# Kernel tuning notes

Measured on AMD Instinct MI355X. Metric: run time of the kernel, lower is better.

## Reference

```python
import math
import jax, jax.numpy as jnp
from jax import lax

D_MODEL = 2048
BATCH = 2
SEQ = 8192
DEPTH = 4

HEAD_DIM = 64
Q_CHUNK = 128
A_CONFIGS = ((128, 1), (512, 4), (2048, 16))
N_A_GROUPS = len(A_CONFIGS)
A_HEADS_PER_GROUP = 4
A_HEADS = N_A_GROUPS * A_HEADS_PER_GROUP
A_BLOCK = 128
B_HEADS = 8
MOBA_BLOCK = 256
MOBA_TOPK = 3
C_KV_HEADS = 3
C_GROUP = 4
C_HEADS = C_KV_HEADS * C_GROUP
CMP_STRIDE = 16
CMP_LEN = 2 * CMP_STRIDE
CMP_HIDDEN = 128
SLC_BLOCK = 64
SLC_TOPN = 16
WIN = 512
FORCE_SCORE = 1e9
N_HEADS = A_HEADS + B_HEADS + C_HEADS
MIX_WIDTH = N_HEADS * HEAD_DIM
A_WIDTH = 3 * A_HEADS * HEAD_DIM
B_WIDTH = 3 * B_HEADS * HEAD_DIM
C_Q_WIDTH = C_HEADS * HEAD_DIM
C_KV_WIDTH = 6 * C_KV_HEADS * HEAD_DIM
C_GATE_WIDTH = 3 * C_HEADS
IN_WIDTH = A_WIDTH + B_WIDTH + C_Q_WIDTH + C_KV_WIDTH + C_GATE_WIDTH
D_FF = 5632
CONV_WIDTH = 3
N_BUCKETS = 32
T5_MAX_DIST = 2048
EPS = 1e-6
NEG = -1e30
Q_SCALE = HEAD_DIM ** -0.5


def rmsnorm(x, g):
    x32 = x.astype(jnp.float32)
    y = x32 * lax.rsqrt(jnp.mean(x32 * x32, axis=-1, keepdims=True) + EPS)
    return (y * g.astype(jnp.float32)).astype(x.dtype)


def t5_bucket(dist):
    n = jnp.maximum(dist, 0)
    max_exact = N_BUCKETS // 2
    nf = jnp.maximum(n, 1).astype(jnp.float32)
    large = max_exact + (jnp.log(nf / max_exact) / math.log(T5_MAX_DIST / max_exact)
                         * (N_BUCKETS - max_exact)).astype(jnp.int32)
    large = jnp.minimum(large, N_BUCKETS - 1)
    return jnp.where(n < max_exact, n, large)


def masked_softmax(s, mask):
    s32 = jnp.where(mask, s.astype(jnp.float32), NEG)
    m = jnp.max(s32, axis=-1, keepdims=True)
    e = jnp.where(mask, jnp.exp(s32 - m), 0.0)
    den = jnp.sum(e, axis=-1, keepdims=True)
    p = e / jnp.maximum(den, 1e-30)
    lse = m[..., 0] + jnp.log(jnp.maximum(den[..., 0], 1e-30))
    return p, lse


def dilated_group(q, k, v, window, dilation, tbl):
    B, S, H, dh = q.shape
    L = S // dilation
    nq = -(-L // A_BLOCK)
    Lp = nq * A_BLOCK
    nback = window // dilation

    def to_class(t):
        t = t.reshape(B, L, dilation, H, dh).transpose(0, 2, 3, 1, 4)
        return jnp.pad(t, ((0, 0), (0, 0), (0, 0), (0, Lp - L), (0, 0)))

    def band(t):
        tp = jnp.pad(t, ((0, 0), (0, 0), (0, 0), (A_BLOCK, 0), (0, 0)))
        prev = tp[:, :, :, :Lp].reshape(B, dilation, H, nq, A_BLOCK, dh)
        cur = t.reshape(B, dilation, H, nq, A_BLOCK, dh)
        return jnp.concatenate([prev, cur], axis=4)

    qb = to_class(q).reshape(B, dilation, H, nq, A_BLOCK, dh)
    kb = band(to_class(k))
    vb = band(to_class(v))
    a = jnp.arange(A_BLOCK)[:, None]
    bk = jnp.arange(2 * A_BLOCK)[None, :]
    rel = a + A_BLOCK - bk
    key_idx = jnp.arange(nq)[:, None, None] * A_BLOCK - A_BLOCK + bk[None]
    mask = (rel >= 0)[None] & (rel <= nback)[None] & (key_idx >= 0)
    bias = tbl[:, t5_bucket(rel * dilation)]
    s = jnp.einsum('bdhnqe,bdhnke->bdhnqk', qb, kb) + bias[:, None]
    p, lse = masked_softmax(s, mask)
    o = jnp.einsum('bdhnqk,bdhnke->bdhnqe', p.astype(v.dtype), vb)
    o = o.reshape(B, dilation, H, Lp, dh)[:, :, :, :L].transpose(0, 3, 1, 2, 4).reshape(B, S, H, dh)
    lse = lse.reshape(B, dilation, H, Lp)[:, :, :, :L].transpose(0, 3, 1, 2).reshape(B, S, H)
    return o, lse


def dilated_mixer(pA, tbl_a):
    B, S = pA.shape[:2]
    outs, lses = [], []
    for g, (w, d) in enumerate(A_CONFIGS):
        o, lse = dilated_group(pA[:, :, g, 0] * Q_SCALE, pA[:, :, g, 1], pA[:, :, g, 2], w, d,
                               tbl_a[g * A_HEADS_PER_GROUP:(g + 1) * A_HEADS_PER_GROUP])
        outs.append(o)
        lses.append(lse)
    alpha = jax.nn.softmax(jnp.stack(lses, axis=2), axis=2)
    o = jnp.stack(outs, axis=2) * alpha[..., None].astype(outs[0].dtype)
    return o.reshape(B, S, A_HEADS * HEAD_DIM)


def moba_mixer(q, k, v, tbl):
    B, S, H, dh = q.shape
    q, k, v = (t.transpose(0, 2, 1, 3) for t in (q, k, v))
    nb = -(-S // MOBA_BLOCK)
    Sp = nb * MOBA_BLOCK
    kp = jnp.pad(k, ((0, 0), (0, 0), (0, Sp - S), (0, 0)))
    vp = jnp.pad(v, ((0, 0), (0, 0), (0, Sp - S), (0, 0)))
    kb = kp.reshape(B, H, nb, MOBA_BLOCK, dh)
    vb = vp.reshape(B, H, nb, MOBA_BLOCK, dh)
    kmean = jnp.mean(kb.astype(jnp.float32), axis=3).astype(k.dtype)
    topk = min(MOBA_TOPK, nb)
    ar_b = jnp.arange(B)[:, None, None, None]
    ar_h = jnp.arange(H)[None, :, None, None]
    blk_off = jnp.arange(MOBA_BLOCK)

    def chunk(c):
        start = c * Q_CHUNK
        t = start + jnp.arange(Q_CHUNK)
        ob = start // MOBA_BLOCK
        qc = lax.dynamic_slice_in_dim(q, start, Q_CHUNK, axis=2)
        gate = jnp.einsum('bhqe,bhne->bhqn', qc, kmean).astype(jnp.float32)
        past = jnp.arange(nb) < ob
        gate = jnp.where(past, gate, NEG)
        _, idx = lax.top_k(gate, topk)
        sel_ok = idx < ob
        ks = kb[ar_b, ar_h, idx].reshape(B, H, Q_CHUNK, topk * MOBA_BLOCK, dh)
        vs = vb[ar_b, ar_h, idx].reshape(B, H, Q_CHUNK, topk * MOBA_BLOCK, dh)
        pos_s = (idx[..., None] * MOBA_BLOCK + blk_off).reshape(B, H, Q_CHUNK, topk * MOBA_BLOCK)
        mask_s = jnp.repeat(sel_ok, MOBA_BLOCK, axis=-1)
        ko = lax.dynamic_slice_in_dim(kp, ob * MOBA_BLOCK, MOBA_BLOCK, axis=2)
        vo = lax.dynamic_slice_in_dim(vp, ob * MOBA_BLOCK, MOBA_BLOCK, axis=2)
        pos_o = ob * MOBA_BLOCK + blk_off
        mask_o = jnp.broadcast_to(pos_o[None, :] <= t[:, None], (B, H, Q_CHUNK, MOBA_BLOCK))
        s_s = (jnp.einsum('bhqe,bhqke->bhqk', qc, ks)
               + tbl[ar_h, t5_bucket(t[None, None, :, None] - pos_s)])
        s_o = (jnp.einsum('bhqe,bhke->bhqk', qc, ko)
               + tbl[:, t5_bucket(t[:, None] - pos_o[None, :])][None])
        p, _ = masked_softmax(jnp.concatenate([s_s, s_o], -1), jnp.concatenate([mask_s, mask_o], -1))
        p = p.astype(v.dtype)
        n_sel = topk * MOBA_BLOCK
        return (jnp.einsum('bhqk,bhqke->bhqe', p[..., :n_sel], vs)
                + jnp.einsum('bhqk,bhke->bhqe', p[..., n_sel:], vo))

    outs = lax.map(chunk, jnp.arange(S // Q_CHUNK))
    return outs.transpose(1, 0, 3, 2, 4).reshape(B, S, H * dh)


def nsa_mixer(q, kvC, gates, cmp_w1, cmp_w2, cmp_pe, tbl):
    B, S, _, dh = q.shape
    KV, G = C_KV_HEADS, C_GROUP
    q = q.reshape(B, S, KV, G, dh).transpose(0, 2, 3, 1, 4)
    k_cmp, v_cmp, k_slc, v_slc, k_win, v_win = (kvC[:, :, i].transpose(0, 2, 1, 3) for i in range(6))
    gates = gates.reshape(B, S, KV, G, 3).transpose(0, 2, 3, 1, 4)
    n_cmp = S // CMP_STRIDE - 1
    n_slc = S // SLC_BLOCK
    n_sel = min(SLC_TOPN, n_slc)

    def compress(t, w1, w2, pe):
        sub = t.reshape(B, KV, S // CMP_STRIDE, CMP_STRIDE, dh)
        blocks = jnp.concatenate([sub[:, :, :-1], sub[:, :, 1:]], axis=3) + pe
        return jax.nn.gelu(blocks.reshape(B, KV, n_cmp, CMP_LEN * dh) @ w1) @ w2

    kc = compress(k_cmp, cmp_w1[0], cmp_w2[0], cmp_pe[0])
    vc = compress(v_cmp, cmp_w1[1], cmp_w2[1], cmp_pe[1])
    cmp_end = jnp.arange(n_cmp) * CMP_STRIDE + CMP_LEN - 1
    ci = jnp.arange(n_cmp)[:, None] * CMP_STRIDE
    sj = jnp.arange(n_slc)[None, :] * SLC_BLOCK
    overlap = ((ci < sj + SLC_BLOCK) & (ci + CMP_LEN > sj)).astype(jnp.float32)
    ksb = k_slc.reshape(B, KV, n_slc, SLC_BLOCK, dh)
    vsb = v_slc.reshape(B, KV, n_slc, SLC_BLOCK, dh)
    kwp = jnp.pad(k_win, ((0, 0), (0, 0), (WIN, 0), (0, 0)))
    vwp = jnp.pad(v_win, ((0, 0), (0, 0), (WIN, 0), (0, 0)))
    tbl_kgn = tbl.reshape(KV, G, N_BUCKETS)
    tbl_kng = tbl_kgn.transpose(0, 2, 1)
    ar_b = jnp.arange(B)[:, None, None, None]
    ar_kv = jnp.arange(KV)[None, :, None, None]
    slc_off = jnp.arange(SLC_BLOCK)
    jj = jnp.arange(n_slc)[None, :]

    def chunk(c):
        start = c * Q_CHUNK
        t = start + jnp.arange(Q_CHUNK)
        qc = lax.dynamic_slice_in_dim(q, start, Q_CHUNK, axis=3)
        s_c = jnp.einsum('bkgqe,bkne->bkgqn', qc, kc)
        p_c, _ = masked_softmax(s_c, cmp_end[None, :] <= t[:, None])
        o_c = jnp.einsum('bkgqn,bkne->bkgqe', p_c.astype(v_cmp.dtype), vc)
        imp = jnp.einsum('bkgqn,nj->bkqj', p_c, overlap)
        own = (t // SLC_BLOCK)[:, None]
        valid = jj <= own
        forced = (jj == 0) | (jj == own) | (jj == own - 1)
        score = jnp.where(valid, jnp.where(forced, FORCE_SCORE, imp), -1.0)
        _, idx = lax.top_k(score, n_sel)
        ks = ksb[ar_b, ar_kv, idx].reshape(B, KV, Q_CHUNK, n_sel * SLC_BLOCK, dh)
        vs = vsb[ar_b, ar_kv, idx].reshape(B, KV, Q_CHUNK, n_sel * SLC_BLOCK, dh)
        pos = (idx[..., None] * SLC_BLOCK + slc_off).reshape(B, KV, Q_CHUNK, n_sel * SLC_BLOCK)
        dist = t[None, None, :, None] - pos
        bias_s = tbl_kng[ar_kv, t5_bucket(dist)].transpose(0, 1, 4, 2, 3)
        s_s = jnp.einsum('bkgqe,bkqse->bkgqs', qc, ks) + bias_s
        p_s, _ = masked_softmax(s_s, (dist >= 0)[:, :, None])
        o_s = jnp.einsum('bkgqs,bkqse->bkgqe', p_s.astype(v_slc.dtype), vs)
        kw = lax.dynamic_slice_in_dim(kwp, start, Q_CHUNK + WIN, axis=2)
        vw = lax.dynamic_slice_in_dim(vwp, start, Q_CHUNK + WIN, axis=2)
        pos_w = start - WIN + jnp.arange(Q_CHUNK + WIN)
        dist_w = t[:, None] - pos_w[None, :]
        mask_w = (dist_w >= 0) & (dist_w < WIN) & (pos_w[None, :] >= 0)
        s_w = jnp.einsum('bkgqe,bkse->bkgqs', qc, kw) + tbl_kgn[:, :, t5_bucket(dist_w)]
        p_w, _ = masked_softmax(s_w, mask_w)
        o_w = jnp.einsum('bkgqs,bkse->bkgqe', p_w.astype(v_win.dtype), vw)
        g = lax.dynamic_slice_in_dim(gates, start, Q_CHUNK, axis=3).astype(o_c.dtype)
        return g[..., 0:1] * o_c + g[..., 1:2] * o_s + g[..., 2:3] * o_w

    outs = lax.map(chunk, jnp.arange(S // Q_CHUNK))
    return outs.transpose(1, 0, 4, 2, 3, 5).reshape(B, S, C_HEADS * dh)


def conv_ffn(h, w_up, conv_w, conv_b, w_down):
# ... rest of the reference not shown
```

## Files before the change

### kernel.hip

```cpp
#include <hip/hip_runtime.h>
#include <hip/hip_cooperative_groups.h>
#include <cstdio>
#include <cstdint>
namespace cg = cooperative_groups;
namespace pg8 {
#define PG8_LAS __attribute__((address_space(3)))
typedef unsigned short bf16_t;
typedef short bf16x8 __attribute__((ext_vector_type(8)));
typedef float f32x4 __attribute__((ext_vector_type(4)));
typedef unsigned u32x4 __attribute__((ext_vector_type(4)));
constexpr int BM = 256, BK = 64, HALF = 128, HTB = HALF * BK * 2  , STAGE_BYTES = 8 * HTB, NXCD = 8, WGM = 8;

__host__ __device__ __forceinline__ int lds_byte(int r, int c) { const int st = (r >> 4) * 2 + (c >> 5), rr = r & 15, cc = c & 31, ob = rr * 64 + cc * 2; return st * 1024 + (ob ^ (((ob >> 9) & 1) << 5)); }
__host__ __device__ __forceinline__ void stage_rc(int b, int& R, int& C) { const int st = b / 1024, sb = b % 1024, swz = sb ^ (((sb >> 9) & 1) << 5); R = (st >> 1) * 16 + swz / 64; C = (st & 1) * 32 + (swz % 64) / 2; }
__host__ __device__ __forceinline__ int perm32(int rho) { const int n = rho >> 4, i = rho & 15; return 8 * (i >> 2) + 4 * n + (i & 3); }

struct Unit { int pm, pn; };
struct Gemm { const bf16_t* A; const bf16_t* Bt; int M, N, K; };

struct StaticOrder {
    int nM, nN, nwg, G, c;
    __host__ __device__ void init(int M, int N, int G_, int c_) { nM = M / BM; nN = N / BM; nwg = nM * nN; G = G_; c = c_; }
    __host__ __device__ bool next(int i, Unit& u) const {
        const long L = (long)i * G + c; if (L >= nwg) return false;
// ... 31 lines not shown
        for (int j = 0; j < 2; ++j) { float sm = 0.f;
#pragma unroll
            for (int i = 0; i < 8; ++i) sm += (t[j][i][0] + t[j][i][1]) + (t[j][i][2] + t[j][i][3]);
            rsv[j] = 1.0f / sqrtf(sm * (1.0f / 2048.0f) + 1e-6f); }
        const int row0 = rbase + fr; const int col0 = u.pn * BM + wc * 32 + 8 * fq;
#pragma unroll
        for (int ai = 0; ai < 2; ++ai)
#pragma unroll
            for (int m = 0; m < 4; ++m) { const int q = ai * 64 + m * 16 + fr; const float v0 = __shfl(rsv[0], q >> 1), v1 = __shfl(rsv[1], q >> 1); const float rs = (q & 1) ? v1 : v0;
                bf16_t* rowp = O + (size_t)(row0 + ai * HALF + m * 16) * ldc + col0;
#pragma unroll
                for (int bj = 0; bj < 2; ++bj) { const f32x4 v0_ = acc[ai][bj][m][0] * rs, v1_ = acc[ai][bj][m][1] * rs; u32x4 w;
                    w.x = cvt_pk_bf16(v0_[0], v0_[1]); w.y = cvt_pk_bf16(v0_[2], v0_[3]); w.z = cvt_pk_bf16(v1_[0], v1_[1]); w.w = cvt_pk_bf16(v1_[2], v1_[3]);
                    *(u32x4*)(rowp + bj * HALF) = w; } }
    }
};
struct EpiResid {
    static constexpr bool PERM = false, AFTER_DRAIN = false;
    const float* base; float* X; bf16_t* XB; float* ssp;
    __device__ __forceinline__ void operator()(const f32x4 (&acc)[2][2][4][2], const Unit& u, int wr, int wc, int fr, int fq) const {
        typedef unsigned u32x2v __attribute__((ext_vector_type(2)));
        const int row0 = u.pm * BM + wr * 64 + fr; const int col0 = u.pn * BM + wc * 32 + 4 * fq;
#pragma unroll
        for (int ai = 0; ai < 2; ++ai)
#pragma unroll
            for (int m = 0; m < 4; ++m) { const int row = row0 + ai * HALF + m * 16; const size_t off = (size_t)row * 2048 + col0; float ss = 0.f;
#pragma unroll
                for (int bj = 0; bj < 2; ++bj)
#pragma unroll
                    for (int n = 0; n < 2; ++n) { const size_t o2 = off + bj * HALF + n * 16; const f32x4 v = *(const f32x4*)(base + o2) + acc[ai][bj][m][n];
                        *(f32x4*)(X + o2) = v; u32x2v w; w.x = cvt_pk_bf16(v[0], v[1]); w.y = cvt_pk_bf16(v[2], v[3]); *(u32x2v*)(XB + o2) = w;
                        ss += (v[0] * v[0] + v[1] * v[1]) + (v[2] * v[2] + v[3] * v[3]); }
                ss += __shfl_xor(ss, 16); ss += __shfl_xor(ss, 32);
                if (fq == 0) ssp[(size_t)row * 32 + u.pn * 4 + wc] = ss;
                asm volatile("" ::: "memory"); }
    }
};
template <class Epi, class Sched, bool ALIGN_EPI = false, bool SP2 = false>
__device__ __forceinline__ void gemm_phase(PG8_LAS unsigned char* lds, const Gemm g, const Sched& S, const Epi& E, const int wid_in) {
    int lane_; asm volatile("v_mbcnt_lo_u32_b32 %0, -1, 0\n\tv_mbcnt_hi_u32_b32 %0, -1, %0" : "=v"(lane_)); const int wid = wid_in, lane = lane_, tid = wid * 64 + lane, wr = wid >> 2, wc = wid & 3, fr = lane & 15, fq = lane >> 4;
    const int K = g.K, nt = K / BK;
    unsigned voffA[2], voffB[2];
#pragma unroll
    for (int i = 0; i < 2; ++i) { int R, C; stage_rc(tid * 16 + i * 8192, R, C); const int Rb = Epi::PERM ? ((R & ~31) + perm32(R & 31)) : R;
        voffA[i] = (unsigned)(R * K + C) * 2u; voffB[i] = (unsigned)(Rb * K + C) * 2u; }
    const size_t kstep = (size_t)(BK * 2);
    const size_t hstep = (size_t)HALF * K * 2;
    const size_t tstep = 2 * hstep;
    const unsigned ldsw = (unsigned)wid * 1024u;
    const int aoff = lds_byte(wr * 64 + fr, fq * 8), boff = lds_byte(wc * 32 + fr, fq * 8);
#define PG8_SA(b, h) (((b) * 2 + (h)) * HTB)
#define PG8_SB(b, h) ((4 + (b) * 2 + (h)) * HTB)
#define PG8_STAGE(bufoff, gbase, voff) do { _Pragma("unroll") for (int _i = 0; _i < 2; ++_i) \
        __builtin_amdgcn_global_load_lds((const unsigned*)((const char*)(gbase) + (voff)[_i]), (PG8_LAS unsigned*)(lds + (bufoff) + ldsw + _i * 8192), 16, 0, 0); } while (0)
#define PG8_LDA(dst, b, h) do { _Pragma("unroll") for (int m = 0; m < 4; ++m) _Pragma("unroll") for (int k = 0; k < 2; ++k) dst[m][k] = *(const PG8_LAS bf16x8*)(lds + PG8_SA(b, h) + aoff + m * 2048 + k * 1024); } while (0)
#define PG8_LDB(dst, b, h) do { _Pragma("unroll") for (int n = 0; n < 2; ++n) _Pragma("unroll") for (int k = 0; k < 2; ++k) dst[n][k] = *(const PG8_LAS bf16x8*)(lds + PG8_SB(b, h) + boff + n * 2048 + k * 1024); } while (0)
#define PG8_MMA(ai, bj, At, Bt) do { __builtin_amdgcn_s_setprio(1); _Pragma("unroll") for (int m = 0; m < 4; ++m) _Pragma("unroll") for (int n = 0; n < 2; ++n) _Pragma("unroll") for (int k = 0; k < 2; ++k) \
        acc[ai][bj][m][n] = __builtin_amdgcn_mfma_f32_16x16x32_bf16(Bt[n][k], At[m][k], acc[ai][bj][m][n], 0, 0, 0); __builtin_amdgcn_s_setprio(0); } while (0)
// ... 166 lines not shown
__device__ __forceinline__ float fexp2(float x) { return __builtin_amdgcn_exp2f(x); }
__device__ __forceinline__ int lane_id_opaque() { int l_; asm volatile("v_mbcnt_lo_u32_b32 %0, -1, 0\n\tv_mbcnt_hi_u32_b32 %0, -1, %0" : "=v"(l_)); return l_; }
#define LDS_BARRIER() do { asm volatile("s_waitcnt lgkmcnt(0)" ::: "memory"); __builtin_amdgcn_s_barrier(); asm volatile("" ::: "memory"); } while (0)
__device__ __forceinline__ void lds_wait() { asm volatile("s_waitcnt lgkmcnt(0)" ::: "memory"); }
__device__ __forceinline__ s16x4 tr_read(const LAS unsigned char* p) { return __builtin_bit_cast(s16x4, __builtin_amdgcn_ds_read_tr16_b64_v4i16((LAS s16x4*)p)); }
__device__ __forceinline__ f32x4 mfma16(bf16x8 a, bf16x8 b, f32x4 c) { return __builtin_amdgcn_mfma_f32_16x16x32_bf16(a, b, c, 0, 0, 0); }

__device__ __forceinline__ int t5_bucket(int n) {
    if (n < 16) return n < 0 ? 0 : n;
    int b = 16;
    b += n >= 22; b += n >= 30; b += n >= 40; b += n >= 54; b += n >= 73; b += n >= 99; b += n >= 134; b += n >= 182;
    b += n >= 246; b += n >= 332; b += n >= 450; b += n >= 609; b += n >= 825; b += n >= 1117; b += n >= 1513;
    return b;
}
__device__ __forceinline__ bool is_qcol(int n) { return (n < 2304) ? ((n % 768) < 256) : ((n < 2816) || (n >= 3840 && n < 4608)); }

template <int MODE>
__device__ __forceinline__ void p0_item(const float* W, int K, int Nsrc, bf16_t* WT, const float* kscale, LAS float* scr, int kb, int nb, int lane) {
    const int k0 = 64 * kb, n0 = 32 * nb;
    const int nd = n0 + (lane & 31);
    int sc = nd; float cs = 1.f; bool ok = true;
    if (MODE == 0) { ok = nd < INW; if (is_qcol(nd)) cs = 0.125f; }
    if (MODE == 2) { const int pn = nd >> 8, r = nd & 255; sc = (r >= 128 ? DFF : 0) + 128 * pn + (r & 127); }
#pragma unroll 8
    for (int i = 0; i < 32; ++i) { const int kk = 2 * i + (lane >> 5); float v = 0.f;
        if (ok) { v = W[(size_t)(k0 + kk) * Nsrc + sc] * cs; if (MODE != 1) v *= kscale[k0 + kk]; }
        scr[kk * 33 + (lane & 31)] = v; }
    lds_wait();
    const int c = lane & 7;
#pragma unroll
    for (int j = 0; j < 4; ++j) { const int n = (lane >> 3) + 8 * j; const LAS float* s = scr + (8 * c) * 33 + n;
        u32x4 o; o.x = cvtpk(s[0 * 33], s[1 * 33]); o.y = cvtpk(s[2 * 33], s[3 * 33]); o.z = cvtpk(s[4 * 33], s[5 * 33]); o.w = cvtpk(s[6 * 33], s[7 * 33]);
        *(u32x4*)(WT + (size_t)(n0 + n) * K + k0 + 8 * c) = o; }
    lds_wait();
}

__device__ __forceinline__ void p0_prologue(const Params& P, LAS unsigned char* lds, int tid, int lane, int wave) {
    unsigned char* ws = P.ws;
    LAS float* scr = (LAS float*)(lds + wave * 16384);
    const int G = gridDim.x, gw = blockIdx.x * NWAVES + wave, NGW = G * NWAVES;
    constexpr int I_IN = 32 * (INP / 32), I_OUT = 32 * 64, I_UP = 32 * (UPW / 32), I_DN = (DFF / 64) * 64, I_W1 = 2 * 32 * 4, I_W2 = 2 * 2 * 2;
    constexpr int I_LAYER = I_IN + I_OUT + I_UP + I_DN + I_W1 + I_W2;
    for (int it = gw; it < DEPTH * I_LAYER; it += NGW) {
        const int l = it / I_LAYER; int r = it % I_LAYER;
        if (r < I_IN) { p0_item<0>(P.w_in + (size_t)l * DM * INW, DM, INW, (bf16_t*)(ws + WS_WIN + l * SZ_WIN), P.norm_attn + l * DM, scr, r / (INP / 32), r % (INP / 32), lane); continue; } r -= I_IN;
        if (r < I_OUT) { p0_item<1>(P.w_out + (size_t)l * DM * DM, DM, DM, (bf16_t*)(ws + WS_WOUT + l * SZ_WOUT), nullptr, scr, r / 64, r % 64, lane); continue; } r -= I_OUT;
        if (r < I_UP) { p0_item<2>(P.w_up + (size_t)l * DM * UPW, DM, UPW, (bf16_t*)(ws + WS_WUP + l * SZ_WUP), P.norm_mlp + l * DM, scr, r / (UPW / 32), r % (UPW / 32), lane); continue; } r -= I_UP;
        if (r < I_DN) { p0_item<1>(P.w_down + (size_t)l * DFF * DM, DFF, DM, (bf16_t*)(ws + WS_WDN + l * SZ_WDN), nullptr, scr, r / 64, r % 64, lane); continue; } r -= I_DN;
        if (r < I_W1) { const int i = r / 128, rr = r % 128; p0_item<1>(P.cmp_w1 + (size_t)(l * 2 + i) * 2048 * 128, 2048, 128, (bf16_t*)(ws + WS_W1T) + (size_t)(l * 2 + i) * 128 * 2048, nullptr, scr, rr / 4, rr % 4, lane); continue; } r -= I_W1;
        { const int i = r / 4, rr = r % 4; p0_item<1>(P.cmp_w2 + (size_t)(l * 2 + i) * 128 * 64, 128, 64, (bf16_t*)(ws + WS_W2T) + (size_t)(l * 2 + i) * 64 * 128, nullptr, scr, rr / 2, rr % 2, lane); }
// ... 8 lines not shown
        if (lane < 32) ((float*)(ws + WS_SSP))[(size_t)m * 32 + lane] = (lane == 0) ? s : 0.f;
    }
    for (int i = blockIdx.x * NTHREADS + tid; i < 32 * LUTN; i += G * NTHREADS) { const int h = i / LUTN, n = i % LUTN; ((float*)(ws + WS_GLUT))[i] = P.rel[h * 32 + t5_bucket(n)] * LOG2E; }
    if (blockIdx.x < DEPTH * 2) {
        __syncthreads();
        const int li = blockIdx.x, kp = tid >> 7, hid = tid & 127; const float* pe = P.cmp_pe + (size_t)li * 2048; const float* w1 = P.cmp_w1 + (size_t)li * 2048 * 128;
        float s = 0.f;
#pragma unroll 8
        for (int k = kp * 512; k < kp * 512 + 512; ++k) s += pe[k] * w1[(size_t)k * 128 + hid];
        LAS float* red = (LAS float*)lds; red[tid] = s; __syncthreads();
        if (tid < 128) ((float*)(ws + WS_CPE))[li * 128 + tid] = (red[tid] + red[tid + 128]) + (red[tid + 256] + red[tid + 384]);
        __syncthreads();
    }
}

struct Src { const bf16_t* kb; const bf16_t* vb; int stride; int dil; int roff; };

template <int QG, int MODE>
__device__ __forceinline__ void flash_tile(LAS unsigned char* lds, const int buf, const int k0, const int tag, const int dil, const bf16x8 (&qf)[QG][2], f32x4 (&o)[QG][4], float (&m)[QG], float (&l)[QG],
                                           const int qc, const int qcw_min, const int qcw_max, const int maxrel, const LAS unsigned* selp, const LAS unsigned* wunp,
                                           const float (&invl)[QG], LAS float* impw, const bool imp_acc, const LAS float* lut, float& carryB, const int lane) {
    const int g = lane >> 4, i16 = lane & 15;
    bool skip = (k0 > qcw_max) || (maxrel != 0x7fffffff && k0 + 63 < qcw_min - maxrel);
    if (tag >= 0) { const unsigned w = wunp[tag >> 5]; if (!((w >> (tag & 31)) & 1u)) skip = true; }
    if (MODE & 4) skip = false;
    if (!skip) {
        const LAS unsigned char* Ks = lds + (buf ? L_K1 : L_K0);
        const LAS unsigned char* Vs = lds + (buf ? L_V1 : L_V0);
        bool allowed = true;
        if (tag >= 0) { const unsigned w = selp[tag >> 5]; allowed = ((w >> (tag & 31)) & 1u) != 0u; }
        float impA[4] = {0.f, 0.f, 0.f, 0.f}, impB[4] = {0.f, 0.f, 0.f, 0.f};
        const int dl_ = qcw_min - (k0 + 63), dh_ = qcw_max - k0;
        bool uni = (k0 >= 0) && (dl_ >= 0) && (maxrel == 0x7fffffff || dh_ <= maxrel);
        if (MODE & 1) uni = uni && (t5_bucket(dl_ * dil) == t5_bucket(dh_ * dil));
        const unsigned uni_di = (unsigned)(dl_ * dil) < (unsigned)(LUTN - 1) ? (unsigned)(dl_ * dil) : (unsigned)(LUTN - 1);
#pragma unroll
        for (int qg = 0; qg < QG; ++qg) {
            bf16x8 kf[4][2];
#pragma unroll
            for (int kt = 0; kt < 4; ++kt)
#pragma unroll
                for (int ks = 0; ks < 2; ++ks) kf[kt][ks] = *(const LAS bf16x8*)(Ks + (16 * kt + i16) * KP + ks * 64 + g * 16);
            __builtin_amdgcn_sched_barrier(0);
            f32x4 s[4];
#pragma unroll
            for (int kt = 0; kt < 4; ++kt) { s[kt] = (f32x4){0.f, 0.f, 0.f, 0.f};
#pragma unroll
                for (int ks = 0; ks < 2; ++ks) s[kt] = mfma16(kf[kt][ks], qf[qg][ks], s[kt]); }
            bf16x8 vfr[4][2];
            if (!(MODE & 2)) {
#pragma unroll
                for (int dt = 0; dt < 4; ++dt)
#pragma unroll
                    for (int s2 = 0; s2 < 2; ++s2) { const LAS unsigned char* vp = Vs + (32 * s2 + 4 * g + (i16 >> 2)) * KP + (16 * dt + 4 * (i16 & 3)) * 2;
                        const s16x4 lo = tr_read(vp), hi = tr_read(vp + 16 * KP);
                        vfr[dt][s2] = (bf16x8){lo[0], lo[1], lo[2], lo[3], hi[0], hi[1], hi[2], hi[3]}; }
            }
// ... 50 lines not shown
            }
            if (QG > 1) asm volatile("" ::: "memory");
        }
        if (MODE & 4) {
            const int srcl = (lane + 48) & 63;
#pragma unroll
            for (int kt = 0; kt < 4; ++kt) { const float pb = (kt == 0) ? carryB : impB[kt == 0 ? 0 : kt - 1];
                const float x0 = __shfl(pb, srcl), x1 = __shfl(impB[kt], srcl); const float add = (g == 0) ? x0 : x1;
                const int J = 4 * ((k0 >> 4) + kt) + g; const float prevv = imp_acc ? impw[i16 * 128 + J] : 0.f; impw[i16 * 128 + J] = prevv + impA[kt] + add; }
            carryB = impB[3];
        }
    }
}

template <int QG, int MODE>
__device__ __forceinline__ void flash_run(LAS unsigned char* lds, const Src S, const int ntiles, const bf16x8 (&qf)[QG][2], f32x4 (&o)[QG][4], float (&m)[QG], float (&l)[QG],
                                          const int qc, const int qcw_min, const int qcw_max, const int maxrel, const LAS unsigned* selp, const LAS unsigned* wunp,
                                          const float (&invl)[QG], LAS float* impw, const bool imp_acc, const int lutslot, const int lane, const int tid) {
    const LAS int* tl = (const LAS int*)(lds + L_TL);
    const LAS float* lut = (const LAS float*)(lds + L_LUT) + lutslot * LUTN;
    const int srow = tid >> 3, sch = tid & 7;
    u32x4 kr0 = {0, 0, 0, 0}, vr0 = {0, 0, 0, 0}, kr1 = {0, 0, 0, 0}, vr1 = {0, 0, 0, 0};
    float carryB = 0.f;
#define FL_ISSUE(i, KR, VR) do { int c_ = tl[2 * (i)] + srow; c_ = c_ < 0 ? 0 : c_; const size_t off_ = (size_t)(c_ * S.dil + S.roff) * S.stride + sch * 8; \
        KR = *(const u32x4*)(S.kb + off_); if (!(MODE & 2)) VR = *(const u32x4*)(S.vb + off_); } while (0)
#define FL_COMMIT(b, KR, VR) do { *(LAS u32x4*)(lds + ((b) ? L_K1 : L_K0) + srow * KP + sch * 16) = KR; if (!(MODE & 2)) *(LAS u32x4*)(lds + ((b) ? L_V1 : L_V0) + srow * KP + sch * 16) = VR; } while (0)
#define FL_TILE(i, b) flash_tile<QG, MODE>(lds, b, tl[2 * (i)], tl[2 * (i) + 1], S.dil, qf, o, m, l, qc, qcw_min, qcw_max, maxrel, selp, wunp, invl, impw, imp_acc, lut, carryB, lane)
    LDS_BARRIER();
    if (ntiles > 0) { FL_ISSUE(0, kr0, vr0); if (ntiles > 1) FL_ISSUE(1, kr1, vr1); FL_COMMIT(0, kr0, vr0); }
    LDS_BARRIER();
    for (int i = 0; i < ntiles; i += 2) {
        if (i + 2 < ntiles) FL_ISSUE(i + 2, kr0, vr0);
        FL_TILE(i, 0);
        if (i + 1 < ntiles) FL_COMMIT(1, kr1, vr1);
        LDS_BARRIER();
        if (i + 1 >= ntiles) break;
        if (i + 3 < ntiles) FL_ISSUE(i + 3, kr1, vr1);
        FL_TILE(i + 1, 1);
        if (i + 2 < ntiles) FL_COMMIT(0, kr0, vr0);
        LDS_BARRIER();
    }
#undef FL_ISSUE
#undef FL_COMMIT
#undef FL_TILE
}

template <int QG> __device__ __forceinline__ void flash_init(f32x4 (&o)[QG][4], float (&m)[QG], float (&l)[QG]) {
#pragma unroll
    for (int q = 0; q < QG; ++q) { m[q] = -1e30f; l[q] = 0.f;
#pragma unroll
        for (int d = 0; d < 4; ++d) o[q][d] = (f32x4){0.f, 0.f, 0.f, 0.f}; }
}
__device__ __forceinline__ void load_lut(LAS unsigned char* lds, const float* glut, int head, int slot, int tid) {
    LAS float* lut = (LAS float*)(lds + L_LUT) + slot * LUTN; const float* src = glut + (size_t)head * LUTN;
    for (int i = tid; i < LUTN; i += NTHREADS) lut[i] = src[i];
}
__device__ __forceinline__ int next_unit(unsigned* ctr, LAS unsigned char* lds, int tid) {
    LAS int* slot = (LAS int*)(lds + L_MISC);
    __syncthreads();
    if (tid == 0) *slot = (int)atomicAdd(ctr, 1u);
    __syncthreads();
    return *slot;
}

__device__ __forceinline__ void unit_mixA(const Params& P, LAS unsigned char* lds, int uid, int tid, int lane, int wave) {
    unsigned char* ws = P.ws; const bf16_t* proj = (const bf16_t*)(ws + WS_PROJ);
    const int b = uid / 768; int rem = uid % 768; const int gi = rem / 256; rem %= 256; const int hs = rem / 64, idx = rem % 64;
    const int d = gi == 0 ? 1 : (gi == 1 ? 4 : 16); const int rc = idx % d, nb = idx / d;
    const int g = lane >> 4, i16 = lane & 15;
    load_lut(lds, (const float*)(ws + WS_GLUT), gi * 4 + hs, 0, tid);
    const int ntiles = nb == 0 ? 2 : 4;
    if (tid < 4) { LAS int* tl = (LAS int*)(lds + L_TL); const int i = tid + (nb == 0 ? 2 : 0); if (i < 4) { tl[2 * tid] = nb * 128 - 128 + 64 * i; tl[2 * tid + 1] = -1; } }
    const int qi = nb * 128 + 16 * wave + i16; const int tok = qi * d + rc; const size_t row = (size_t)b * SEQ + tok;
    const int colq = A_OFF + gi * 768 + hs * 64;
    bf16x8 qf[1][2];
#pragma unroll
    for (int ks = 0; ks < 2; ++ks) qf[0][ks] = *(const bf16x8*)(proj + row * INP + colq + ks * 32 + g * 8);
    f32x4 o[1][4]; float m[1], l[1]; flash_init<1>(o, m, l);
    const float il[1] = {0.f};
    Src S{proj + (size_t)b * SEQ * INP + colq + 256, proj + (size_t)b * SEQ * INP + colq + 512, INP, d, rc};
    flash_run<1, 1>(lds, S, ntiles, qf, o, m, l, qi, nb * 128 + 16 * wave, nb * 128 + 16 * wave + 15, 128, nullptr, nullptr, il, nullptr, false, 0, lane, tid);
    const float inv = l[0] > 0.f ? 1.f / l[0] : 0.f;
    bf16_t* O = (bf16_t*)(ws + WS_O) + row * 2048 + gi * 256 + hs * 64;
#pragma unroll
    for (int dt = 0; dt < 4; ++dt) { u32x2 w; w.x = cvtpk(o[0][dt][0] * inv, o[0][dt][1] * inv); w.y = cvtpk(o[0][dt][2] * inv, o[0][dt][3] * inv); *(u32x2*)(O + 16 * dt + 4 * g) = w; }
    if (g == 0) ((float*)(ws + WS_LSE))[row * 12 + gi * 4 + hs] = (m[0] + __log2f(fmaxf(l[0], 1e-30f))) * LN2;
}

__device__ __forceinline__ void unit_moba(const Params& P, LAS unsigned char* lds, int b, int h, int c, int tid, int lane, int wave) {
    unsigned char* ws = P.ws; const bf16_t* proj = (const bf16_t*)(ws + WS_PROJ);
    const int g = lane >> 4, i16 = lane & 15;
    const int t0 = c * 128, ob = t0 >> 8;
    load_lut(lds, (const float*)(ws + WS_GLUT), 12 + h, 0, tid);
    LAS float* km = (LAS float*)(lds + L_IMP);
    { const float* src = (const float*)(ws + WS_KMEAN) + (size_t)(b * 8 + h) * 2048; for (int i = tid; i < 2048; i += NTHREADS) km[i] = src[i]; }
    LAS unsigned* misc = (LAS unsigned*)(lds + L_MISC);
    if (tid == 0) misc[1] = 0u;
    __syncthreads();
    const int tok = t0 + 16 * wave + i16; const size_t row = (size_t)b * SEQ + tok;
    const int colq = B_OFF + h * 64;
    bf16x8 qf[1][2];
#pragma unroll
    for (int ks = 0; ks < 2; ++ks) qf[0][ks] = *(const bf16x8*)(proj + row * INP + colq + ks * 32 + g * 8);
    unsigned sel = 0u;
    if (ob > 0) {
        float gt[8];
#pragma unroll
        for (int k = 0; k < 8; ++k) gt[k] = 0.f;
#pragma unroll 1
        for (int dc = 0; dc < 8; ++dc) { const u32x4 qw = *(const u32x4*)(proj + row * INP + colq + dc * 8);
            const float q0 = bflo(qw.x), q1 = bfhi(qw.x), q2 = bflo(qw.y), q3 = bfhi(qw.y), q4 = bflo(qw.z), q5 = bfhi(qw.z), q6 = bflo(qw.w), q7 = bfhi(qw.w);
#pragma unroll
            for (int k = 0; k < 8; ++k) { const LAS f32x4* kr = (const LAS f32x4*)(km + (8 * g + k) * 64 + dc * 8); const f32x4 a = kr[0], bq = kr[1];
                gt[k] += (q0 * a[0] + q1 * a[1]) + (q2 * a[2] + q3 * a[3]) + (q4 * bq[0] + q5 * bq[1]) + (q6 * bq[2] + q7 * bq[3]); } }
#pragma unroll
        for (int k = 0; k < 8; ++k) if (8 * g + k >= ob) gt[k] = -INFINITY;
#pragma unroll
        for (int it = 0; it < 3; ++it) {
// ... 20 lines not shown
    for (int w8 = 0; w8 < 8; ++w8) um |= ((const LAS unsigned*)(lds + L_WUN))[w8 * 4];
    if (tid == 0) { LAS int* tl = (LAS int*)(lds + L_TL); int n = 0;
        for (int blk = 0; blk < ob; ++blk) if ((um >> blk) & 1u) for (int s4 = 0; s4 < 4; ++s4) { tl[2 * n] = blk * 256 + 64 * s4; tl[2 * n + 1] = blk; ++n; }
        for (int k0 = ob * 256; k0 < t0 + 128; k0 += 64) { tl[2 * n] = k0; tl[2 * n + 1] = -1; ++n; }
        misc[2] = (unsigned)n; }
    __syncthreads();
    const int ntiles = (int)misc[2];
    f32x4 o[1][4]; float m[1], l[1]; flash_init<1>(o, m, l);
    const float il[1] = {0.f};
    Src S{proj + (size_t)b * SEQ * INP + colq + 512, proj + (size_t)b * SEQ * INP + colq + 1024, INP, 1, 0};
    flash_run<1, 1>(lds, S, ntiles, qf, o, m, l, tok, t0 + 16 * wave, t0 + 16 * wave + 15, 0x7fffffff, selS + (16 * wave + i16) * 4, wunS, il, nullptr, false, 0, lane, tid);
    const float inv = l[0] > 0.f ? 1.f / l[0] : 0.f;
    bf16_t* O = (bf16_t*)(ws + WS_O) + row * 2048 + 768 + h * 64;
#pragma unroll
    for (int dt = 0; dt < 4; ++dt) { u32x2 w; w.x = cvtpk(o[0][dt][0] * inv, o[0][dt][1] * inv); w.y = cvtpk(o[0][dt][2] * inv, o[0][dt][3] * inv); *(u32x2*)(O + 16 * dt + 4 * g) = w; }
}

__device__ __forceinline__ float sigmoidf_(float x) { return 1.f / (1.f + __expf(-x)); }
__device__ __forceinline__ void unit_nsa(const Params& P, LAS unsigned char* lds, int b, int kv, int c, int tid, int lane, int wave) {
    unsigned char* ws = P.ws; const bf16_t* proj = (const bf16_t*)(ws + WS_PROJ);
    const int g = lane >> 4, i16 = lane & 15;
    const int t0 = c * 128;
    const int tok = t0 + 16 * wave + i16; const size_t row = (size_t)b * SEQ + tok;
    for (int q = 0; q < 4; ++q) load_lut(lds, (const float*)(ws + WS_GLUT), 20 + kv * 4 + q, q, tid);
    LAS int* tl = (LAS int*)(lds + L_TL);
    LAS unsigned* misc = (LAS unsigned*)(lds + L_MISC);
    LAS unsigned* selS = (LAS unsigned*)(lds + L_SEL);
    LAS float* impw = (LAS float*)(lds + L_IMP) + wave * 2048;
    const int ntc = ((t0 + 96) >> 4) / 64 + 1;
    if (tid < ntc) { tl[2 * tid] = 64 * tid; tl[2 * tid + 1] = -1; }
    if (tid < 4) misc[4 + tid] = 0u;
    LAS unsigned* wunS = (LAS unsigned*)(lds + L_WUN) + wave * 4;
    float* tot = (float*)(ws + WS_TOT) + row * 768 + (kv * 4) * 64;
    const bf16_t* gatep = proj + row * INP + CG_OFF + (kv * 4) * 3;
    const int qcc = (tok - 31) >> 4;
    const int qcw0 = (t0 + 16 * wave - 31) >> 4, qcw1 = (t0 + 16 * wave + 15 - 31) >> 4;
#pragma unroll 1
    for (int hp = 0; hp < 2; ++hp) {
        bf16x8 qf[2][2];
#pragma unroll
        for (int q = 0; q < 2; ++q)
#pragma unroll
            for (int ks = 0; ks < 2; ++ks) qf[q][ks] = *(const bf16x8*)(proj + row * INP + CQ_OFF + (kv * 4 + hp * 2 + q) * 64 + ks * 32 + g * 8);
        f32x4 o[2][4]; float m[2], l[2]; flash_init<2>(o, m, l);
        float il[2] = {0.f, 0.f};
#ifdef NSA_CMP_FAKEKV
        Src S{proj + (size_t)b * SEQ * INP + CKV_OFF + 4 * 192 + kv * 64, proj + (size_t)b * SEQ * INP + CKV_OFF + 5 * 192 + kv * 64, INP, 1, 0};
// ... 142 lines not shown
        u32x2 w; w.x = cvtpk(oc[0], oc[1]); w.y = cvtpk(oc[2], oc[3]); *(u32x2*)(dst + 16 * et + 4 * g) = w; }
}
__device__ __forceinline__ void item_kmean(const Params& P, int it, int lane) {
    unsigned char* ws = P.ws; const bf16_t* proj = (const bf16_t*)(ws + WS_PROJ);
    const int blk = it & 31, h = (it >> 5) & 7, b = it >> 8;
    const bf16_t* src = proj + ((size_t)b * SEQ + blk * 256) * INP + B_OFF + 512 + h * 64 + lane;
    float s = 0.f;
#pragma unroll 8
    for (int r = 0; r < 256; ++r) s += bf2f(src[(size_t)r * INP]);
    ((float*)(ws + WS_KMEAN))[(size_t)it * 64 + lane] = s * (1.f / 256.f);
}
__device__ __forceinline__ void item_combineA(const Params& P, int row, int lane) {
    unsigned char* ws = P.ws; const float* lse = (const float*)(ws + WS_LSE) + (size_t)row * 12; bf16_t* O = (bf16_t*)(ws + WS_O) + (size_t)row * 2048;
#pragma unroll
    for (int k = 0; k < 3; ++k) { const int chunk = lane + 64 * k; const int col = 4 * chunk; const int gi = col >> 8, hs = (col >> 6) & 3;
        const float a0 = lse[hs], a1 = lse[4 + hs], a2 = lse[8 + hs]; const float mx = fmaxf(a0, fmaxf(a1, a2));
        const float e0 = __expf(a0 - mx), e1 = __expf(a1 - mx), e2 = __expf(a2 - mx); const float al = (gi == 0 ? e0 : (gi == 1 ? e1 : e2)) / (e0 + e1 + e2);
        const u32x2 w = *(const u32x2*)(O + col); u32x2 r; r.x = cvtpk(bflo(w.x) * al, bfhi(w.x) * al); r.y = cvtpk(bflo(w.y) * al, bfhi(w.y) * al); *(u32x2*)(O + col) = r; }
}

__device__ __forceinline__ void phase_conv(const Params& P, int layer, int tid) {
    unsigned char* ws = P.ws; const bf16_t* U = (const bf16_t*)(ws + WS_U); bf16_t* ACT = (bf16_t*)(ws + WS_ACT);
    const float* cw = P.conv_w + (size_t)layer * 3 * UPW; const float* cb = P.conv_b + (size_t)layer * UPW;
    constexpr int NCH = DFF / 8, TB = 16, NTB = MROWS / TB;
    for (int it = blockIdx.x * NTHREADS + tid; it < NCH * NTB; it += gridDim.x * NTHREADS) {
        const int ch = it % NCH, tb = it / NCH; const int c = ch * 8; const int ua = 256 * (c >> 7) + (c & 127);
        float wa[3][8], wg[3][8], ba[8], bg[8];
#pragma unroll
        for (int j = 0; j < 3; ++j)
#pragma unroll
            for (int e = 0; e < 8; ++e) { wa[j][e] = cw[(size_t)j * UPW + c + e]; wg[j][e] = cw[(size_t)j * UPW + DFF + c + e]; }
#pragma unroll
        for (int e = 0; e < 8; ++e) { ba[e] = cb[c + e]; bg[e] = cb[DFF + c + e]; }
        const int row0 = tb * TB; const bool first = (row0 % SEQ) == 0;
        float a1[8], a2[8], g1[8], g2[8];
        {
            u32x4 pa1 = {0, 0, 0, 0}, pa2 = {0, 0, 0, 0}, pg1 = {0, 0, 0, 0}, pg2 = {0, 0, 0, 0};
            if (!first) { pa1 = *(const u32x4*)(U + (size_t)(row0 - 1) * UPW + ua); pa2 = *(const u32x4*)(U + (size_t)(row0 - 2) * UPW + ua);
                          pg1 = *(const u32x4*)(U + (size_t)(row0 - 1) * UPW + ua + 128); pg2 = *(const u32x4*)(U + (size_t)(row0 - 2) * UPW + ua + 128); }
#pragma unroll
            for (int e = 0; e < 4; ++e) { a1[2 * e] = bflo(pa1[e]); a1[2 * e + 1] = bfhi(pa1[e]); a2[2 * e] = bflo(pa2[e]); a2[2 * e + 1] = bfhi(pa2[e]);
                                          g1[2 * e] = bflo(pg1[e]); g1[2 * e + 1] = bfhi(pg1[e]); g2[2 * e] = bflo(pg2[e]); g2[2 * e + 1] = bfhi(pg2[e]); }
        }
#pragma unroll 4
        for (int t = 0; t < TB; ++t) {
            const u32x4 pa = *(const u32x4*)(U + (size_t)(row0 + t) * UPW + ua), pg = *(const u32x4*)(U + (size_t)(row0 + t) * UPW + ua + 128);
            float a0[8], g0[8], r[8];
#pragma unroll
            for (int e = 0; e < 4; ++e) { a0[2 * e] = bflo(pa[e]); a0[2 * e + 1] = bfhi(pa[e]); g0[2 * e] = bflo(pg[e]); g0[2 * e + 1] = bfhi(pg[e]); }
#pragma unroll
            for (int e = 0; e < 8; ++e) { const float ya = ba[e] + wa[0][e] * a0[e] + wa[1][e] * a1[e] + wa[2][e] * a2[e]; const float yg = bg[e] + wg[0][e] * g0[e] + wg[1][e] * g1[e] + wg[2][e] * g2[e];
                r[e] = ya * yg / (1.f + __expf(-yg)); a2[e] = a1[e]; a1[e] = a0[e]; g2[e] = g1[e]; g1[e] = g0[e]; }
            u32x4 w; w.x = cvtpk(r[0], r[1]); w.y = cvtpk(r[2], r[3]); w.z = cvtpk(r[4], r[5]); w.w = cvtpk(r[6], r[7]);
            *(u32x4*)(ACT + (size_t)(row0 + t) * DFF + c) = w;
        }
    }
}

#define XB_TMO      128
#define XB_XCNT(j)  (256  + 64 * (j))
#define XB_XSUB(j)  (1280 + 64 * (j))
#define XB_XGEN(j)  (2304 + 64 * (j))
#define XB_TOP      3328
#define XB_TOPGEN   3392
#define XCD_BAR_WORDS 3456
#define XB_SPIN_CAP (1u << 27)

__device__ __forceinline__ unsigned xb_ld(unsigned* p)              { return __hip_atomic_load(p, __ATOMIC_RELAXED, __HIP_MEMORY_SCOPE_AGENT); }
__device__ __forceinline__ unsigned xb_add(unsigned* p, unsigned v) { return __hip_atomic_fetch_add(p, v, __ATOMIC_RELAXED, __HIP_MEMORY_SCOPE_AGENT); }
__device__ __forceinline__ unsigned xb_xcc_id() { return (unsigned)__builtin_amdgcn_s_getreg((3 << 11) | 20) & 0xFu; }
#define XB_SPIN(cond, bar) do { unsigned _sp = 0; while (cond) { __builtin_amdgcn_s_sleep(1); \
    if ((++_sp & 255u) == 0u) { if (xb_ld(&(bar)[XB_TMO])) break; if (_sp > XB_SPIN_CAP) { atomicAdd(&(bar)[XB_TMO], 1u); break; } } } } while (0)

struct XcdBarrier {
    unsigned* bar; unsigned x;
// ... 179 lines not shown
```

Before: 12.74 ms.

## Batch global loads ahead of use in epilogue, prologue, conv, and LUT paths

Several phases now issue all of their global loads into registers up front, behind a scheduling barrier, before consuming them. This covers the residual epilogue base reads, the weight-transpose prologue, LUT and k-mean staging into LDS, and the causal conv, which now uses 8-row tiles with all rows preloaded and vectorised weight loads. Tile indices and the selection bitmask are made wave-uniform with readfirstlane, and the T5 bucket uniformity check is replaced by a single distance threshold. The aim is more memory-level parallelism at the cost of higher register pressure; the bucket shortcut only flags tiles beyond the last bucket boundary as uniform, so fewer tiles may take the fast path.

Measured after the change: 12.09 ms. 1.05x faster.

```diff
diff --git a/kernel.hip b/kernel.hip
--- a/kernel.hip
+++ b/kernel.hip
@@ -77,18 +77,27 @@
         typedef unsigned u32x2v __attribute__((ext_vector_type(2)));
         const int row0 = u.pm * BM + wr * 64 + fr; const int col0 = u.pn * BM + wc * 32 + 4 * fq;
 #pragma unroll
-        for (int ai = 0; ai < 2; ++ai)
+        for (int ai = 0; ai < 2; ++ai) {
+            f32x4 bs[4][2][2];
+#pragma unroll
+            for (int m = 0; m < 4; ++m)
+#pragma unroll
+                for (int bj = 0; bj < 2; ++bj)
+#pragma unroll
+                    for (int n = 0; n < 2; ++n) bs[m][bj][n] = *(const f32x4*)(base + (size_t)(row0 + ai * HALF + m * 16) * 2048 + col0 + bj * HALF + n * 16);
+            __builtin_amdgcn_sched_barrier(0);
 #pragma unroll
             for (int m = 0; m < 4; ++m) { const int row = row0 + ai * HALF + m * 16; const size_t off = (size_t)row * 2048 + col0; float ss = 0.f;
 #pragma unroll
                 for (int bj = 0; bj < 2; ++bj)
 #pragma unroll
-                    for (int n = 0; n < 2; ++n) { const size_t o2 = off + bj * HALF + n * 16; const f32x4 v = *(const f32x4*)(base + o2) + acc[ai][bj][m][n];
+                    for (int n = 0; n < 2; ++n) { const size_t o2 = off + bj * HALF + n * 16; const f32x4 v = bs[m][bj][n] + acc[ai][bj][m][n];
                         *(f32x4*)(X + o2) = v; u32x2v w; w.x = cvt_pk_bf16(v[0], v[1]); w.y = cvt_pk_bf16(v[2], v[3]); *(u32x2v*)(XB + o2) = w;
                         ss += (v[0] * v[0] + v[1] * v[1]) + (v[2] * v[2] + v[3] * v[3]); }
                 ss += __shfl_xor(ss, 16); ss += __shfl_xor(ss, 32);
-                if (fq == 0) ssp[(size_t)row * 32 + u.pn * 4 + wc] = ss;
-                asm volatile("" ::: "memory"); }
+                if (fq == 0) ssp[(size_t)row * 32 + u.pn * 4 + wc] = ss; }
+            asm volatile("" ::: "memory");
+        }
     }
 };
 template <class Epi, class Sched, bool ALIGN_EPI = false, bool SP2 = false>
@@ -301,10 +310,13 @@
     int sc = nd; float cs = 1.f; bool ok = true;
     if (MODE == 0) { ok = nd < INW; if (is_qcol(nd)) cs = 0.125f; }
     if (MODE == 2) { const int pn = nd >> 8, r = nd & 255; sc = (r >= 128 ? DFF : 0) + 128 * pn + (r & 127); }
-#pragma unroll 8
-    for (int i = 0; i < 32; ++i) { const int kk = 2 * i + (lane >> 5); float v = 0.f;
-        if (ok) { v = W[(size_t)(k0 + kk) * Nsrc + sc] * cs; if (MODE != 1) v *= kscale[k0 + kk]; }
-        scr[kk * 33 + (lane & 31)] = v; }
+    float wv[32], kv_[32];
+    const float* wp_ = W + (size_t)(k0 + (lane >> 5)) * Nsrc + (ok ? sc : 0);
+#pragma unroll
+    for (int i = 0; i < 32; ++i) { wv[i] = wp_[(size_t)(2 * i) * Nsrc]; kv_[i] = (MODE != 1) ? kscale[k0 + 2 * i + (lane >> 5)] : 1.f; }
+    __builtin_amdgcn_sched_barrier(0);
+#pragma unroll
+    for (int i = 0; i < 32; ++i) { const int kk = 2 * i + (lane >> 5); scr[kk * 33 + (lane & 31)] = ok ? wv[i] * cs * kv_[i] : 0.f; }
     lds_wait();
     const int c = lane & 7;
 #pragma unroll
@@ -359,7 +371,7 @@
                                            const float (&invl)[QG], LAS float* impw, const bool imp_acc, const LAS float* lut, float& carryB, const int lane) {
     const int g = lane >> 4, i16 = lane & 15;
     bool skip = (k0 > qcw_max) || (maxrel != 0x7fffffff && k0 + 63 < qcw_min - maxrel);
-    if (tag >= 0) { const unsigned w = wunp[tag >> 5]; if (!((w >> (tag & 31)) & 1u)) skip = true; }
+    if (tag >= 0) { const unsigned w = (unsigned)__builtin_amdgcn_readfirstlane((int)wunp[tag >> 5]); if (!((w >> (tag & 31)) & 1u)) skip = true; }
     if (MODE & 4) skip = false;
     if (!skip) {
         const LAS unsigned char* Ks = lds + (buf ? L_K1 : L_K0);
@@ -369,7 +381,7 @@
         float impA[4] = {0.f, 0.f, 0.f, 0.f}, impB[4] = {0.f, 0.f, 0.f, 0.f};
         const int dl_ = qcw_min - (k0 + 63), dh_ = qcw_max - k0;
         bool uni = (k0 >= 0) && (dl_ >= 0) && (maxrel == 0x7fffffff || dh_ <= maxrel);
-        if (MODE & 1) uni = uni && (t5_bucket(dl_ * dil) == t5_bucket(dh_ * dil));
+        if (MODE & 1) uni = uni && (dl_ * dil >= 1513);
         const unsigned uni_di = (unsigned)(dl_ * dil) < (unsigned)(LUTN - 1) ? (unsigned)(dl_ * dil) : (unsigned)(LUTN - 1);
 #pragma unroll
         for (int qg = 0; qg < QG; ++qg) {
@@ -466,10 +478,10 @@
     const int srow = tid >> 3, sch = tid & 7;
     u32x4 kr0 = {0, 0, 0, 0}, vr0 = {0, 0, 0, 0}, kr1 = {0, 0, 0, 0}, vr1 = {0, 0, 0, 0};
     float carryB = 0.f;
-#define FL_ISSUE(i, KR, VR) do { int c_ = tl[2 * (i)] + srow; c_ = c_ < 0 ? 0 : c_; const size_t off_ = (size_t)(c_ * S.dil + S.roff) * S.stride + sch * 8; \
+#define FL_ISSUE(i, KR, VR) do { int c_ = __builtin_amdgcn_readfirstlane(tl[2 * (i)]) + srow; c_ = c_ < 0 ? 0 : c_; const size_t off_ = (size_t)(c_ * S.dil + S.roff) * S.stride + sch * 8; \
         KR = *(const u32x4*)(S.kb + off_); if (!(MODE & 2)) VR = *(const u32x4*)(S.vb + off_); } while (0)
 #define FL_COMMIT(b, KR, VR) do { *(LAS u32x4*)(lds + ((b) ? L_K1 : L_K0) + srow * KP + sch * 16) = KR; if (!(MODE & 2)) *(LAS u32x4*)(lds + ((b) ? L_V1 : L_V0) + srow * KP + sch * 16) = VR; } while (0)
-#define FL_TILE(i, b) flash_tile<QG, MODE>(lds, b, tl[2 * (i)], tl[2 * (i) + 1], S.dil, qf, o, m, l, qc, qcw_min, qcw_max, maxrel, selp, wunp, invl, impw, imp_acc, lut, carryB, lane)
+#define FL_TILE(i, b) flash_tile<QG, MODE>(lds, b, __builtin_amdgcn_readfirstlane(tl[2 * (i)]), __builtin_amdgcn_readfirstlane(tl[2 * (i) + 1]), S.dil, qf, o, m, l, qc, qcw_min, qcw_max, maxrel, selp, wunp, invl, impw, imp_acc, lut, carryB, lane)
     LDS_BARRIER();
     if (ntiles > 0) { FL_ISSUE(0, kr0, vr0); if (ntiles > 1) FL_ISSUE(1, kr1, vr1); FL_COMMIT(0, kr0, vr0); }
     LDS_BARRIER();
@@ -495,9 +507,15 @@
 #pragma unroll
         for (int d = 0; d < 4; ++d) o[q][d] = (f32x4){0.f, 0.f, 0.f, 0.f}; }
 }
-__device__ __forceinline__ void load_lut(LAS unsigned char* lds, const float* glut, int head, int slot, int tid) {
-    LAS float* lut = (LAS float*)(lds + L_LUT) + slot * LUTN; const float* src = glut + (size_t)head * LUTN;
-    for (int i = tid; i < LUTN; i += NTHREADS) lut[i] = src[i];
+template <int NH>
+__device__ __forceinline__ void load_lut(LAS unsigned char* lds, const float* glut, int head0, int tid) {
+    LAS float* lut = (LAS float*)(lds + L_LUT); const float* src = glut + (size_t)head0 * LUTN;
+    float v[NH * 3];
+#pragma unroll
+    for (int i = 0; i < NH * 3; ++i) v[i] = src[tid + NTHREADS * i];
+    __builtin_amdgcn_sched_barrier(0);
+#pragma unroll
+    for (int i = 0; i < NH * 3; ++i) lut[tid + NTHREADS * i] = v[i];
 }
 __device__ __forceinline__ int next_unit(unsigned* ctr, LAS unsigned char* lds, int tid) {
     LAS int* slot = (LAS int*)(lds + L_MISC);
@@ -512,7 +530,7 @@
     const int b = uid / 768; int rem = uid % 768; const int gi = rem / 256; rem %= 256; const int hs = rem / 64, idx = rem % 64;
     const int d = gi == 0 ? 1 : (gi == 1 ? 4 : 16); const int rc = idx % d, nb = idx / d;
     const int g = lane >> 4, i16 = lane & 15;
-    load_lut(lds, (const float*)(ws + WS_GLUT), gi * 4 + hs, 0, tid);
+    load_lut<1>(lds, (const float*)(ws + WS_GLUT), gi * 4 + hs, tid);
     const int ntiles = nb == 0 ? 2 : 4;
     if (tid < 4) { LAS int* tl = (LAS int*)(lds + L_TL); const int i = tid + (nb == 0 ? 2 : 0); if (i < 4) { tl[2 * tid] = nb * 128 - 128 + 64 * i; tl[2 * tid + 1] = -1; } }
     const int qi = nb * 128 + 16 * wave + i16; const int tok = qi * d + rc; const size_t row = (size_t)b * SEQ + tok;
@@ -535,9 +553,14 @@
     unsigned char* ws = P.ws; const bf16_t* proj = (const bf16_t*)(ws + WS_PROJ);
     const int g = lane >> 4, i16 = lane & 15;
     const int t0 = c * 128, ob = t0 >> 8;
-    load_lut(lds, (const float*)(ws + WS_GLUT), 12 + h, 0, tid);
+    load_lut<1>(lds, (const float*)(ws + WS_GLUT), 12 + h, tid);
     LAS float* km = (LAS float*)(lds + L_IMP);
-    { const float* src = (const float*)(ws + WS_KMEAN) + (size_t)(b * 8 + h) * 2048; for (int i = tid; i < 2048; i += NTHREADS) km[i] = src[i]; }
+    { const float* src = (const float*)(ws + WS_KMEAN) + (size_t)(b * 8 + h) * 2048; float kv4[4];
+#pragma unroll
+      for (int i = 0; i < 4; ++i) kv4[i] = src[tid + NTHREADS * i];
+      __builtin_amdgcn_sched_barrier(0);
+#pragma unroll
+      for (int i = 0; i < 4; ++i) km[tid + NTHREADS * i] = kv4[i]; }
     LAS unsigned* misc = (LAS unsigned*)(lds + L_MISC);
     if (tid == 0) misc[1] = 0u;
     __syncthreads();
@@ -604,7 +627,7 @@
     const int g = lane >> 4, i16 = lane & 15;
     const int t0 = c * 128;
     const int tok = t0 + 16 * wave + i16; const size_t row = (size_t)b * SEQ + tok;
-    for (int q = 0; q < 4; ++q) load_lut(lds, (const float*)(ws + WS_GLUT), 20 + kv * 4 + q, q, tid);
+    load_lut<4>(lds, (const float*)(ws + WS_GLUT), 20 + kv * 4, tid);
     LAS int* tl = (LAS int*)(lds + L_TL);
     LAS unsigned* misc = (LAS unsigned*)(lds + L_MISC);
     LAS unsigned* selS = (LAS unsigned*)(lds + L_SEL);
@@ -793,35 +816,32 @@
 __device__ __forceinline__ void phase_conv(const Params& P, int layer, int tid) {
     unsigned char* ws = P.ws; const bf16_t* U = (const bf16_t*)(ws + WS_U); bf16_t* ACT = (bf16_t*)(ws + WS_ACT);
     const float* cw = P.conv_w + (size_t)layer * 3 * UPW; const float* cb = P.conv_b + (size_t)layer * UPW;
-    constexpr int NCH = DFF / 8, TB = 16, NTB = MROWS / TB;
+    constexpr int NCH = DFF / 8, TB = 8, NTB = MROWS / TB;
     for (int it = blockIdx.x * NTHREADS + tid; it < NCH * NTB; it += gridDim.x * NTHREADS) {
         const int ch = it % NCH, tb = it / NCH; const int c = ch * 8; const int ua = 256 * (c >> 7) + (c & 127);
-        float wa[3][8], wg[3][8], ba[8], bg[8];
+        const int row0 = tb * TB; const bool first = (row0 % SEQ) == 0;
+        u32x4 pa[TB + 2], pg[TB + 2];
+#pragma unroll
+        for (int t = 0; t < TB + 2; ++t) { const int r = row0 - 2 + t; const size_t off = (size_t)(r < 0 ? 0 : r) * UPW + ua; pa[t] = *(const u32x4*)(U + off); pg[t] = *(const u32x4*)(U + off + 128); }
+        f32x4 wa4[3][2], wg4[3][2], ba4[2], bg4[2];
 #pragma unroll
         for (int j = 0; j < 3; ++j)
 #pragma unroll
-            for (int e = 0; e < 8; ++e) { wa[j][e] = cw[(size_t)j * UPW + c + e]; wg[j][e] = cw[(size_t)j * UPW + DFF + c + e]; }
-#pragma unroll
-        for (int e = 0; e < 8; ++e) { ba[e] = cb[c + e]; bg[e] = cb[DFF + c + e]; }
-        const int row0 = tb * TB; const bool first = (row0 % SEQ) == 0;
-        float a1[8], a2[8], g1[8], g2[8];
-        {
-            u32x4 pa1 = {0, 0, 0, 0}, pa2 = {0, 0, 0, 0}, pg1 = {0, 0, 0, 0}, pg2 = {0, 0, 0, 0};
-            if (!first) { pa1 = *(const u32x4*)(U + (size_t)(row0 - 1) * UPW + ua); pa2 = *(const u32x4*)(U + (size_t)(row0 - 2) * UPW + ua);
-                          pg1 = *(const u32x4*)(U + (size_t)(row0 - 1) * UPW + ua + 128); pg2 = *(const u32x4*)(U + (size_t)(row0 - 2) * UPW + ua + 128); }
-#pragma unroll
-            for (int e = 0; e < 4; ++e) { a1[2 * e] = bflo(pa1[e]); a1[2 * e + 1] = bfhi(pa1[e]); a2[2 * e] = bflo(pa2[e]); a2[2 * e + 1] = bfhi(pa2[e]);
-                                          g1[2 * e] = bflo(pg1[e]); g1[2 * e + 1] = bfhi(pg1[e]); g2[2 * e] = bflo(pg2[e]); g2[2 * e + 1] = bfhi(pg2[e]); }
-        }
-#pragma unroll 4
+            for (int h = 0; h < 2; ++h) { wa4[j][h] = *(const f32x4*)(cw + (size_t)j * UPW + c + 4 * h); wg4[j][h] = *(const f32x4*)(cw + (size_t)j * UPW + DFF + c + 4 * h); }
+#pragma unroll
+        for (int h = 0; h < 2; ++h) { ba4[h] = *(const f32x4*)(cb + c + 4 * h); bg4[h] = *(const f32x4*)(cb + DFF + c + 4 * h); }
+        __builtin_amdgcn_sched_barrier(0);
+        if (first) { pa[0] = (u32x4){0, 0, 0, 0}; pa[1] = pa[0]; pg[0] = pa[0]; pg[1] = pa[0]; }
+#pragma unroll
         for (int t = 0; t < TB; ++t) {
-            const u32x4 pa = *(const u32x4*)(U + (size_t)(row0 + t) * UPW + ua), pg = *(const u32x4*)(U + (size_t)(row0 + t) * UPW + ua + 128);
-            float a0[8], g0[8], r[8];
-#pragma unroll
-            for (int e = 0; e < 4; ++e) { a0[2 * e] = bflo(pa[e]); a0[2 * e + 1] = bfhi(pa[e]); g0[2 * e] = bflo(pg[e]); g0[2 * e + 1] = bfhi(pg[e]); }
-#pragma unroll
-            for (int e = 0; e < 8; ++e) { const float ya = ba[e] + wa[0][e] * a0[e] + wa[1][e] * a1[e] + wa[2][e] * a2[e]; const float yg = bg[e] + wg[0][e] * g0[e] + wg[1][e] * g1[e] + wg[2][e] * g2[e];
-                r[e] = ya * yg / (1.f + __expf(-yg)); a2[e] = a1[e]; a1[e] = a0[e]; g2[e] = g1[e]; g1[e] = g0[e]; }
+            float r[8];
+#pragma unroll
+            for (int e = 0; e < 8; ++e) { const int w_ = e >> 1; const int h = e >> 2, x = e & 3;
+                const float a0 = (e & 1) ? bfhi(pa[t + 2][w_]) : bflo(pa[t + 2][w_]), a1 = (e & 1) ? bfhi(pa[t + 1][w_]) : bflo(pa[t + 1][w_]), a2 = (e & 1) ? bfhi(pa[t][w_]) : bflo(pa[t][w_]);
+                const float g0 = (e & 1) ? bfhi(pg[t + 2][w_]) : bflo(pg[t + 2][w_]), g1 = (e & 1) ? bfhi(pg[t + 1][w_]) : bflo(pg[t + 1][w_]), g2 = (e & 1) ? bfhi(pg[t][w_]) : bflo(pg[t][w_]);
+                const float ya = ba4[h][x] + wa4[0][h][x] * a0 + wa4[1][h][x] * a1 + wa4[2][h][x] * a2;
+                const float yg = bg4[h][x] + wg4[0][h][x] * g0 + wg4[1][h][x] * g1 + wg4[2][h][x] * g2;
+                r[e] = ya * yg / (1.f + __expf(-yg)); }
             u32x4 w; w.x = cvtpk(r[0], r[1]); w.y = cvtpk(r[2], r[3]); w.z = cvtpk(r[4], r[5]); w.w = cvtpk(r[6], r[7]);
             *(u32x4*)(ACT + (size_t)(row0 + t) * DFF + c) = w;
         }
```
